# Kernel optimization log

Hardware: AMD Instinct MI355X
Metric: run time of the kernel (lower is better)

## Reference

```python
"""Hybrid decoder block: parallel multi-scale causal pooling mixer and native sparse attention (NSA),
merged by per-channel sigmoid gates (Griffin-style), followed by one output projection.

Inputs: x (BATCH, SEQ, D_MODEL) float32 plus per-layer parameters stacked over DEPTH.
Output: (BATCH, SEQ, D_MODEL) = final RMSNorm of the residual stream.
"""
import jax, jax.numpy as jnp
from jax import lax
import numpy as np

D_MODEL = 2048
BATCH = 1
SEQ = 8192
DEPTH = 1

POOL_WIDTH = D_MODEL // 2
POOL_WINDOWS = (2, 4, 8, 16)
N_POOL_GROUPS = len(POOL_WINDOWS)
POOL_GROUP = POOL_WIDTH // N_POOL_GROUPS
N_Q_HEADS = 16
N_KV_HEADS = 4
GROUP = N_Q_HEADS // N_KV_HEADS
HEAD_DIM = D_MODEL // N_Q_HEADS
NSA_WIDTH = N_Q_HEADS * HEAD_DIM
KV_WIDTH = N_KV_HEADS * HEAD_DIM
CMP_BLOCK = 32
CMP_STRIDE = 16
CMP_HIDDEN = 2 * HEAD_DIM
SEL_BLOCK = 64
N_SEL = 16
WINDOW = 512
Q_BLOCK = 128
ROPE_THETA = 10000.0
EPS = 1e-6
NEG = -1e30
FORCE = 1e6
N_BRANCHES = 2
IN_SPLITS = (POOL_WIDTH, POOL_WIDTH, NSA_WIDTH, KV_WIDTH, KV_WIDTH, KV_WIDTH, KV_WIDTH,
             KV_WIDTH, KV_WIDTH, NSA_WIDTH, 3 * N_Q_HEADS)
D_IN = sum(IN_SPLITS)


def rmsnorm(x, w):
    xf = x.astype(jnp.float32)
    y = xf * lax.rsqrt(jnp.mean(xf * xf, axis=-1, keepdims=True) + EPS)
    return (y * w.astype(jnp.float32)).astype(x.dtype)


def rope(x, pos):
    half = HEAD_DIM // 2
    inv = ROPE_THETA ** (-jnp.arange(half, dtype=jnp.float32) / half)
    ang = pos.astype(jnp.float32)[:, None] * inv[None, :]
    cos = jnp.cos(ang)[None, :, None, :]
    sin = jnp.sin(ang)[None, :, None, :]
    xf = x.astype(jnp.float32)
    x1, x2 = xf[..., :half], xf[..., half:]
    return jnp.concatenate([x1 * cos - x2 * sin, x2 * cos + x1 * sin], axis=-1).astype(x.dtype)


def pool_mixer(u, mix, scale):
    b, s, _ = u.shape
    ug = u.reshape(b, s, N_POOL_GROUPS, POOL_GROUP)
    uf = ug.astype(jnp.float32)
    c = jnp.pad(jnp.cumsum(uf, axis=1), ((0, 0), (1, 0), (0, 0), (0, 0)))
    t = np.arange(s)
    win = np.array(POOL_WINDOWS)
    lo = np.maximum(t[:, None] + 1 - win[None, :], 0)
    cnt = jnp.asarray(np.minimum(t[:, None] + 1, win[None, :]).astype(np.float32))
    c_lo = c[:, lo, np.arange(N_POOL_GROUPS)[None, :]]
    mean = (c[:, 1:] - c_lo) / cnt[None, :, :, None]
    pooled = (mean - uf).astype(u.dtype)
    z = jnp.einsum("bsgc,gcd->bsgd", pooled, mix).reshape(b, s, POOL_WIDTH)
    return z * scale


def compress(kraw, pe, w1, w2):
    s = kraw.shape[1]
    n_cmp = (s - CMP_BLOCK) // CMP_STRIDE + 1
    idx = np.arange(n_cmp)[:, None] * CMP_STRIDE + np.arange(CMP_BLOCK)[None, :]
    kb = kraw[:, idx] + pe[None, None, :, None, :]
    hdn = jax.nn.silu(jnp.einsum("bnlhd,ldf->bnhf", kb, w1))
    return jnp.einsum("bnhf,fe->bnhe", hdn, w2)


def nsa_attention(q, kc, vc, ks, vs, kw, vw, gates):
    b, s = q.shape[0], q.shape[1]
    n_cmp = kc.shape[1]
    n_blk = s // SEL_BLOCK
    n_sel = min(N_SEL, n_blk)
    scale = HEAD_DIM ** -0.5
    cmp_end = jnp.arange(n_cmp) * CMP_STRIDE + CMP_BLOCK - 1
    ratio = SEL_BLOCK // CMP_STRIDE
    sub = CMP_BLOCK // CMP_STRIDE
    sel_idx = (np.arange(n_blk)[:, None, None] * ratio + np.arange(ratio)[None, :, None]
               - np.arange(sub)[None, None, :]).reshape(n_blk, ratio * sub)
    sel_valid = jnp.asarray((sel_idx >= 0) & (sel_idx < n_cmp))
    sel_idx = np.clip(sel_idx, 0, n_cmp - 1)
    ks_blk = ks.reshape(b, n_blk, SEL_BLOCK, N_KV_HEADS, HEAD_DIM).transpose(0, 3, 1, 2, 4)
    vs_blk = vs.reshape(b, n_blk, SEL_BLOCK, N_KV_HEADS, HEAD_DIM).transpose(0, 3, 1, 2, 4)
    kw_pad = jnp.pad(kw, ((0, 0), (WINDOW, 0), (0, 0), (0, 0)))
    vw_pad = jnp.pad(vw, ((0, 0), (WINDOW, 0), (0, 0), (0, 0)))
    gather = jax.vmap(jax.vmap(lambda kt, ix: kt[ix]))
    jblk = jnp.arange(n_blk)

    def block(i):
        s0 = i * Q_BLOCK
        qb = lax.dynamic_slice_in_dim(q, s0, Q_BLOCK, axis=1)
        gb = lax.dynamic_slice_in_dim(gates, s0, Q_BLOCK, axis=1)
        tpos = s0 + jnp.arange(Q_BLOCK)
        sc = jnp.einsum("bqhgd,bnhd->bhgqn", qb, kc, preferred_element_type=jnp.float32) * scale
        cvalid = cmp_end[None, :] <= tpos[:, None]
        p_c = jnp.where(cvalid, jax.nn.softmax(jnp.where(cvalid, sc, NEG), axis=-1), 0.0)
        o_c = jnp.einsum("bhgqn,bnhe->bqhge", p_c.astype(vc.dtype), vc)
        imp_c = p_c.sum(axis=2)
        imp = jnp.where(sel_valid, imp_c[..., sel_idx], 0.0).sum(-1)
        jt = (tpos // SEL_BLOCK)[:, None]
        forced = (jblk[None, :] == 0) | (jblk[None, :] == jt) | (jblk[None, :] == jt - 1)
        imp = jnp.where(forced, FORCE, imp)
        imp = jnp.where(jblk[None, :] > jt, NEG, imp)
        _, top = lax.top_k(imp, n_sel)
        kg = gather(ks_blk, top)
        vg = gather(vs_blk, top)
        kpos = top[..., None] * SEL_BLOCK + jnp.arange(SEL_BLOCK)
        svalid = kpos <= tpos[None, None, :, None, None]
        ss = jnp.einsum("bqhgd,bhqnld->bhgqnl", qb, kg, preferred_element_type=jnp.float32) * scale
        ss = jnp.where(svalid[:, :, None], ss, NEG)
        p_s = jax.nn.softmax(ss.reshape(ss.shape[:4] + (-1,)), axis=-1).reshape(ss.shape)
        o_s = jnp.einsum("bhgqnl,bhqnle->bqhge", p_s.astype(vg.dtype), vg)
        kwb = lax.dynamic_slice_in_dim(kw_pad, s0, WINDOW + Q_BLOCK, axis=1)
        vwb = lax.dynamic_slice_in_dim(vw_pad, s0, WINDOW + Q_BLOCK, axis=1)
        wpos = s0 - WINDOW + jnp.arange(WINDOW + Q_BLOCK)
        diff = tpos[:, None] - wpos[None, :]
        wvalid = (diff >= 0) & (diff < WINDOW) & (wpos[None, :] >= 0)
        sw = jnp.einsum("bqhgd,bkhd->bhgqk", qb, kwb, preferred_element_type=jnp.float32) * scale
        p_w = jax.nn.softmax(jnp.where(wvalid, sw, NEG), axis=-1)
        o_w = jnp.einsum("bhgqk,bkhe->bqhge", p_w.astype(vwb.dtype), vwb)
        return gb[..., 0:1] * o_c + gb[..., 1:2] * o_s + gb[..., 2:3] * o_w

    out = lax.map(block, jnp.arange(s // Q_BLOCK))
    return out.transpose(1, 0, 2, 3, 4, 5).reshape(b, s, NSA_WIDTH)


def setup_inputs(seed: int = 0) -> dict:
    key = jax.random.key(seed)
    ks = jax.random.split(key, 20)
    f32 = jnp.float32
    nrm = lambda k, shape, fan: jax.random.normal(k, shape, f32) * (fan ** -0.5)
    L = DEPTH
    return {
        "x": jax.random.normal(ks[0], (BATCH, SEQ, D_MODEL), f32),
        "norm_w": 1.0 + 0.05 * jax.random.normal(ks[1], (L, D_MODEL), f32),
        "w_in": nrm(ks[2], (L, D_MODEL, D_IN), D_MODEL),
        "pool_mix": nrm(ks[3], (L, N_POOL_GROUPS, POOL_GROUP, POOL_GROUP), POOL_GROUP),
        "pool_scale": 1.0 + 0.1 * jax.random.normal(ks[4], (L, POOL_WIDTH), f32),
        "cmp_pe_k": 0.1 * jax.random.normal(ks[5], (L, CMP_BLOCK, HEAD_DIM), f32),
        "cmp_w1_k": nrm(ks[6], (L, CMP_BLOCK, HEAD_DIM, CMP_HIDDEN), CMP_BLOCK * HEAD_DIM),
        "cmp_w2_k": nrm(ks[7], (L, CMP_HIDDEN, HEAD_DIM), CMP_HIDDEN),
        "cmp_pe_v": 0.1 * jax.random.normal(ks[8], (L, CMP_BLOCK, HEAD_DIM), f32),
        "cmp_w1_v": nrm(ks[9], (L, CMP_BLOCK, HEAD_DIM, CMP_HIDDEN), CMP_BLOCK * HEAD_DIM),
        "cmp_w2_v": nrm(ks[10], (L, CMP_HIDDEN, HEAD_DIM), CMP_HIDDEN),
        "w_pool_out": nrm(ks[11], (L, POOL_WIDTH, D_MODEL), POOL_WIDTH),
        "w_nsa_out": nrm(ks[12], (L, NSA_WIDTH, D_MODEL), NSA_WIDTH),
        "w_merge": nrm(ks[13], (L, D_MODEL, N_BRANCHES * D_MODEL), D_MODEL),
        "b_merge": 0.01 * jax.random.normal(ks[14], (L, N_BRANCHES * D_MODEL), f32),
        "w_out": nrm(ks[15], (L, D_MODEL, D_MODEL), D_MODEL),
        "final_norm_w": 1.0 + 0.05 * jax.random.normal(ks[16], (D_MODEL,), f32),
    }


def reference(x, norm_w, w_in, pool_mix, pool_scale, cmp_pe_k, cmp_w1_k, cmp_w2_k,
              cmp_pe_v, cmp_w1_v, cmp_w2_v, w_pool_out, w_nsa_out, w_merge, b_merge,
              w_out, final_norm_w):
    b, s, _ = x.shape
    pos = jnp.arange(s)
    n_cmp = (s - CMP_BLOCK) // CMP_STRIDE + 1
    cmp_pos = jnp.arange(n_cmp) * CMP_STRIDE + CMP_BLOCK - 1
    split_at = np.cumsum(IN_SPLITS)[:-1].tolist()
    for layer in range(DEPTH):
        h = rmsnorm(x, norm_w[layer])
        proj = h @ w_in[layer]
        (u_pool, g_pool, q, kc_raw, vc_raw, k_sel, v_sel, k_win, v_win,
         g_nsa, g_br) = jnp.split(proj, split_at, axis=-1)
        y_pool = pool_mixer(u_pool, pool_mix[layer], pool_scale[layer]) * jax.nn.silu(g_pool)
        y_a = y_pool @ w_pool_out[layer]
        heads = lambda t, n: t.reshape(b, s, n, HEAD_DIM)
        qh = rope(heads(q, N_Q_HEADS), pos).reshape(b, s, N_KV_HEADS, GROUP, HEAD_DIM)
        kc = rope(compress(heads(kc_raw, N_KV_HEADS), cmp_pe_k[layer], cmp_w1_k[layer],
                           cmp_w2_k[layer]), cmp_pos)
        vc = compress(heads(vc_raw, N_KV_HEADS), cmp_pe_v[layer], cmp_w1_v[layer], cmp_w2_v[layer])
        ksh = rope(heads(k_sel, N_KV_HEADS), pos)
        kwh = rope(heads(k_win, N_KV_HEADS), pos)
        gates = jax.nn.sigmoid(g_br).reshape(b, s, N_KV_HEADS, GROUP, 3)
        o_nsa = nsa_attention(qh, kc, vc, ksh, heads(v_sel, N_KV_HEADS), kwh,
                              heads(v_win, N_KV_HEADS), gates)
        y_b = (o_nsa * jax.nn.silu(g_nsa)) @ w_nsa_out[layer]
        gm = jax.nn.sigmoid(h @ w_merge[layer] + b_merge[layer]).reshape(b, s, N_BRANCHES, D_MODEL)
        merged = gm[:, :, 0] * y_a + gm[:, :, 1] * y_b
        x = x + merged @ w_out[layer]
    return rmsnorm(x, final_norm_w)
```

## Files before the change

### kernel.hip

```cpp
#include <hip/hip_runtime.h>
#include <cstdio>
#include <cstdint>

#define LAS __attribute__((address_space(3)))
#define GAS __attribute__((address_space(1)))
typedef unsigned short bf16_t;
typedef short bf16x8 __attribute__((ext_vector_type(8)));
typedef short s16x4 __attribute__((ext_vector_type(4)));
typedef float f32x4 __attribute__((ext_vector_type(4)));
typedef float f32x16 __attribute__((ext_vector_type(16)));
typedef unsigned u32x4 __attribute__((ext_vector_type(4)));
typedef unsigned u32x2 __attribute__((ext_vector_type(2)));
typedef float f32x2_t __attribute__((ext_vector_type(2)));
typedef __bf16 bf16x2_t __attribute__((ext_vector_type(2)));

#ifndef EXP_QKT2
#define EXP_QKT2 0
#endif
#ifndef DUP_PHASE
#define DUP_PHASE -1
#endif
#ifndef N_LAUNCHES_PER_PHASE
#define N_LAUNCHES_PER_PHASE 0
#endif
// ... 702 lines not shown
}
__device__ __forceinline__ void pack_p(const f32x16& p0, const f32x16& p1, bf16x8& pa0, bf16x8& pa1, bf16x8& pa2, bf16x8& pa3) {
#define PK4(P, B_, OUT) do { unsigned a0 = cvtpk_a(P[B_+0], P[B_+1]), a1 = cvtpk_a(P[B_+2], P[B_+3]);                          \
        unsigned b0 = cvtpk_a(P[B_+4], P[B_+5]), b1 = cvtpk_a(P[B_+6], P[B_+7]);                                             \
        auto r0 = __builtin_amdgcn_permlane32_swap(a0, b0, false, false); auto r1 = __builtin_amdgcn_permlane32_swap(a1, b1, false, false); \
        u32x4 w = {r0[0], r1[0], r0[1], r1[1]}; OUT = __builtin_bit_cast(bf16x8, w); } while (0)
    PK4(p0, 0, pa0); PK4(p0, 8, pa1); PK4(p1, 0, pa2); PK4(p1, 8, pa3);
#undef PK4
}
__device__ __forceinline__ void qkt(f32x16& p0, f32x16& p1, const LAS unsigned char* K_buf, int r32, int hi, const bf16x8* qr) {
    p0 = f32x16{}; p1 = f32x16{};
    const LAS unsigned char* kb[4];
#pragma unroll
    for (int dd = 0; dd < 4; ++dd) kb[dd] = K_buf + KSWZ(r32, (dd * 16 + hi * 8) * 2);
#define KLD(F, d0) do { const LAS unsigned char* a_ = kb[(d0) & 3] + ((d0) >> 2) * 128; F##0 = *(const LAS bf16x8*)(a_); F##1 = *(const LAS bf16x8*)(a_ + 32 * 256); \
        const LAS unsigned char* c_ = kb[((d0) + 1) & 3] + (((d0) + 1) >> 2) * 128; F##2 = *(const LAS bf16x8*)(c_); F##3 = *(const LAS bf16x8*)(c_ + 32 * 256); } while (0)
#define KMM(F, d0) do { p0 = __builtin_amdgcn_mfma_f32_32x32x16_bf16(F##0, qr[d0], p0, 0, 0, 0); p1 = __builtin_amdgcn_mfma_f32_32x32x16_bf16(F##1, qr[d0], p1, 0, 0, 0); \
        p0 = __builtin_amdgcn_mfma_f32_32x32x16_bf16(F##2, qr[(d0) + 1], p0, 0, 0, 0); p1 = __builtin_amdgcn_mfma_f32_32x32x16_bf16(F##3, qr[(d0) + 1], p1, 0, 0, 0); } while (0)
    bf16x8 fa0, fa1, fa2, fa3, fb0, fb1, fb2, fb3;
    KLD(fa, 0); KLD(fb, 2); SBAR();
    KMM(fa, 0); KLD(fa, 4); SBAR();
    KMM(fb, 2); KLD(fb, 6); SBAR();
    KMM(fa, 4); SBAR();
    KMM(fb, 6);
#undef KLD
#undef KMM
}
struct VF8 { s16x4 l0, h0, l1, h1, l2, h2, l3, h3; };
#define TRRD(dst, off) asm volatile("ds_read_b64_tr_b16 %0, %1 offset:%2" : "=&v"(dst) : "v"(vb0), "i"(off) : "memory")
__device__ __forceinline__ void pv_read0(VF8& f, int vb0) {
    constexpr int b_ = v_rd_off(0, 0, 0);
    TRRD(f.l0, b_); TRRD(f.h0, b_ + 2048); TRRD(f.l1, b_ + 4096); TRRD(f.h1, b_ + 6144); TRRD(f.l2, b_ + 8192); TRRD(f.h2, b_ + 10240); TRRD(f.l3, b_ + 12288); TRRD(f.h3, b_ + 14336);
}
__device__ __forceinline__ void pv_tile(f32x16* o, int vb0, bf16x8 pa0, bf16x8 pa1, bf16x8 pa2, bf16x8 pa3, VF8& f) {
#define PV_MM(d0, l0, h0, l1, h1, l2, h2, l3, h3) do { \
        o[d0] = __builtin_amdgcn_mfma_f32_32x32x16_bf16(pa0, (bf16x8){l0[0], l0[1], l0[2], l0[3], h0[0], h0[1], h0[2], h0[3]}, o[d0], 0, 0, 0);   \
        o[d0] = __builtin_amdgcn_mfma_f32_32x32x16_bf16(pa1, (bf16x8){l1[0], l1[1], l1[2], l1[3], h1[0], h1[1], h1[2], h1[3]}, o[d0], 0, 0, 0);   \
        o[d0] = __builtin_amdgcn_mfma_f32_32x32x16_bf16(pa2, (bf16x8){l2[0], l2[1], l2[2], l2[3], h2[0], h2[1], h2[2], h2[3]}, o[d0], 0, 0, 0);   \
        o[d0] = __builtin_amdgcn_mfma_f32_32x32x16_bf16(pa3, (bf16x8){l3[0], l3[1], l3[2], l3[3], h3[0], h3[1], h3[2], h3[3]}, o[d0], 0, 0, 0); } while (0)
#define PV_D0(d0) do { s16x4 l0, l1, l2, l3, h0, h1, h2, h3; constexpr int b_ = v_rd_off(d0, 0, 0); \
        TRRD(l0, b_); TRRD(h0, b_ + 2048); TRRD(l1, b_ + 4096); TRRD(h1, b_ + 6144); TRRD(l2, b_ + 8192); TRRD(h2, b_ + 10240); TRRD(l3, b_ + 12288); TRRD(h3, b_ + 14336); \
        asm volatile("s_waitcnt lgkmcnt(0)" ::: "memory"); SBAR(); PV_MM(d0, l0, h0, l1, h1, l2, h2, l3, h3); } while (0)
    asm volatile("s_waitcnt lgkmcnt(0)" ::: "memory"); SBAR(); PV_MM(0, f.l0, f.h0, f.l1, f.h1, f.l2, f.h2, f.l3, f.h3);
    PV_D0(1); PV_D0(2); PV_D0(3);
#undef PV_D0
#undef PV_MM
}
#undef TRRD

enum { M_C1 = 0, M_C2 = 1, M_S = 2, M_W = 3 };
struct Stage { bf16x8 k0, k1, v0, v1; };
__device__ __forceinline__ void stage_load(Stage& sg, const bf16_t* Kp, const bf16_t* Vp, int ld, int j, bool hasv) {
    const int tid = otid(), sr = tid >> 4, sc = (tid & 15) * 8; const size_t k0_ = (size_t)j * 64;
    sg.k0 = *(const bf16x8*)(Kp + (k0_ + sr) * ld + sc); sg.k1 = *(const bf16x8*)(Kp + (k0_ + 32 + sr) * ld + sc);
    if (hasv) { sg.v0 = *(const bf16x8*)(Vp + (k0_ + sr) * ld + sc); sg.v1 = *(const bf16x8*)(Vp + (k0_ + 32 + sr) * ld + sc); }
}
struct RowState { float m, l; };
template <int MODE>
__device__ __forceinline__ void attn_pass(LAS unsigned char* lds, const bf16_t* Kp, const bf16_t* Vp, int ld, int j_lo, int j_hi, const bf16x8* qr, int t, int Tq, const u32x4 sel,
                                          RowState& st, float invl, f32x16* o, bool do_imp, Stage& sg) {
    constexpr bool HASV = MODE != M_C1;
    const int tid = otid(), wid = __builtin_amdgcn_readfirstlane(tid >> 6), lane = tid & 63, r32 = lane & 31, hi = lane >> 5;
    LAS unsigned char* V_lds = lds + L_V; LAS unsigned char* K_lds = lds + L_K;
    LAS float* wsf = (LAS float*)(lds + L_WS) + wid * 64; LAS float* al_l = wsf + 32;
    const int sr = tid >> 4, sc = (tid & 15) * 8, vst0 = v_st(sr, sc), vst1 = v_st(32 + sr, sc), kws = KSWZ(sr, sc * 2);
    const int vb0 = (int)(uintptr_t)V_lds + v_rd_base(lane);
    const int NT = j_hi - j_lo;
#define st_k0 sg.k0
#define st_k1 sg.k1
#define st_v0 sg.v0
#define st_v1 sg.v1
    float m_reg = st.m, l_reg = st.l;
#define SLOAD(j) do { const size_t k0_ = (size_t)(j) * 64; st_k0 = *(const bf16x8*)(Kp + (k0_ + sr) * ld + sc); st_k1 = *(const bf16x8*)(Kp + (k0_ + 32 + sr) * ld + sc); \
        if (HASV) { st_v0 = *(const bf16x8*)(Vp + (k0_ + sr) * ld + sc); st_v1 = *(const bf16x8*)(Vp + (k0_ + 32 + sr) * ld + sc); } } while (0)
#define SWRITE(kof, vof) do { *(LAS bf16x8*)(K_lds + (kof) + kws) = st_k0; *(LAS bf16x8*)(K_lds + (kof) + kws + 32 * 256) = st_k1; \
        if (HASV) { *(LAS bf16x8*)(V_lds + (vof) + vst0) = st_v0; *(LAS bf16x8*)(V_lds + (vof) + vst1) = st_v1; } } while (0)
    const bool late = HASV && wid >= 4;
    bf16x8 pa0, pa1, pa2, pa3;
    SWRITE(0, 0);
    __syncthreads();
    int kof = 0, vof = 0, vprev = 0;
    for (int idx = 0; idx < NT; ++idx) {
        const int j = j_lo + idx, kb = j * 64;
        if (idx + 1 < NT) SLOAD(j + 1);
        if (HASV && late && idx > 0) { SBAR(); VF8 vf; pv_read0(vf, vb0 + vprev); pv_tile(o, vb0 + vprev, pa0, pa1, pa2, pa3, vf); SBAR(); }
        f32x16 p0, p1; qkt(p0, p1, K_lds + kof, r32, hi, qr);
        VF8 vfe; if (HASV && !late) { SBAR(); pv_read0(vfe, vb0 + vof); SBAR(); }
#if EXP_QKT2
        asm volatile("" : "+v"(p0), "+v"(p1)); SBAR(); qkt(p0, p1, K_lds + kof, r32, hi, qr);
#endif
        if (MODE == M_C1 || MODE == M_C2) { const int nmax1 = ((t - 31) >> 4) + 1; mask_range(p0, p1, kb + 4 * hi, (unsigned)(nmax1 > 0 ? nmax1 : 0)); }
        else if (MODE == M_S) { if (j == Tq) mask_range(p0, p1, kb + 4 * hi, (unsigned)(t + 1));
                                else { const unsigned w_ = (j >> 5) == 0 ? sel.x : (j >> 5) == 1 ? sel.y : (j >> 5) == 2 ? sel.z : sel.w; mask_row(p0, p1, ((w_ >> (j & 31)) & 1u) != 0u); } }
        else { if (j == Tq || j + 8 <= Tq) mask_range(p0, p1, kb + 4 * hi - (t - 511), 512u); }
        if (MODE == M_C1) { const float pmax = rowmax32(p0, p1); const float mn = fmaxf(m_reg, pmax); const float alpha = __builtin_amdgcn_exp2f((m_reg - mn) * C2); m_reg = mn;
            const float mnL = -mn * C2;
#pragma unroll
            for (int r = 0; r < 16; ++r) { p0[r] = __builtin_amdgcn_exp2f(fmaf(p0[r], C2, mnL)); p1[r] = __builtin_amdgcn_exp2f(fmaf(p1[r], C2, mnL)); }
            l_reg = l_reg * alpha + rowsum32(p0, p1); }
        else if (MODE == M_C2) { const float mnL = -m_reg * C2;
#pragma unroll
            for (int r = 0; r < 16; ++r) { p0[r] = __builtin_amdgcn_exp2f(fmaf(p0[r], C2, mnL)) * invl; p1[r] = __builtin_amdgcn_exp2f(fmaf(p1[r], C2, mnL)) * invl; }
            if (do_imp) { LAS unsigned* imp = (LAS unsigned*)(lds + L_IMP) + ((wid & 1) * 32 + r32) * IMP_LD + 16 * j + hi;
#pragma unroll
                for (int k = 0; k < 4; ++k) {
                    { const float e_ = p0[4 * k + 3], a_ = 2.f * (p0[4 * k] + p0[4 * k + 1] + p0[4 * k + 2]) + e_;
                      LADD(imp + 2 * k, (unsigned)(a_ * 67108864.f + 0.5f)); LADD(imp + 2 * k + 1, (unsigned)(e_ * 67108864.f + 0.5f)); }
                    { const float e_ = p1[4 * k + 3], a_ = 2.f * (p1[4 * k] + p1[4 * k + 1] + p1[4 * k + 2]) + e_;
                      LADD(imp + 8 + 2 * k, (unsigned)(a_ * 67108864.f + 0.5f)); LADD(imp + 8 + 2 * k + 1, (unsigned)(e_ * 67108864.f + 0.5f)); } } }
            pack_p(p0, p1, pa0, pa1, pa2, pa3); }
        else { const float pmax = rowmax32(p0, p1); float mn, alpha;
            if (__builtin_expect(__all((pmax - m_reg) * SCALE <= THR), 1)) { mn = m_reg; alpha = 1.f; }
            else { mn = fmaxf(m_reg, pmax); alpha = __builtin_amdgcn_exp2f((m_reg - mn) * C2); m_reg = mn; }
            const float mnL = -mn * C2;
#pragma unroll
            for (int r = 0; r < 16; ++r) { p0[r] = __builtin_amdgcn_exp2f(fmaf(p0[r], C2, mnL)); p1[r] = __builtin_amdgcn_exp2f(fmaf(p1[r], C2, mnL)); }
            l_reg = l_reg * alpha + rowsum32(p0, p1);
            pack_p(p0, p1, pa0, pa1, pa2, pa3);
            if (__any(alpha < 1.f)) { if (hi == 0) al_l[r32] = alpha; asm volatile("s_waitcnt lgkmcnt(0)" ::: "memory");
#pragma unroll
                for (int d_ = 0; d_ < 4; ++d_)
#pragma unroll
                    for (int r = 0; r < 16; ++r) o[d_][r] *= al_l[crow(r, hi)]; } }
        if (HASV && !late) { SBAR(); pv_tile(o, vb0 + vof, pa0, pa1, pa2, pa3, vfe); }
        const int kn = kof ^ SHM_K, vn = (vof == 2 * SHM_V) ? 0 : vof + SHM_V;
        if (idx + 1 < NT) { SWRITE(kn, vn); }
        __syncthreads();
        vprev = vof; kof = kn; vof = vn;
    }
    if (HASV) { if (late) { SBAR(); VF8 vf; pv_read0(vf, vb0 + vprev); pv_tile(o, vb0 + vprev, pa0, pa1, pa2, pa3, vf); } __syncthreads(); }
    st.m = m_reg; st.l = l_reg;
#undef SLOAD
#undef SWRITE
#undef st_k0
#undef st_k1
#undef st_v0
#undef st_v1
}

typedef int v8i __attribute__((ext_vector_type(8)));
struct Stage8 { u32x4 k, v; };
constexpr int SHM8 = 8192;
constexpr float THR8 = 0.5f;
__device__ __forceinline__ f32x16 mfma8(v8i a, v8i b, f32x16 c) { return __builtin_amdgcn_mfma_scale_f32_32x32x64_f8f6f4(a, b, c, 0, 0, 0, 0x7F7F7F7F, 0, 0x7F7F7F7F); }
__device__ __forceinline__ int k8_off(int key, int c) { return key * 128 + ((c ^ ((key >> 1) & 7)) << 4); }
__device__ __forceinline__ int v8_off(int d, int c) { return d * 64 + ((c ^ ((d >> 2) & 3)) << 4); }
__device__ __forceinline__ void stage_load8(Stage8& sg, const unsigned char* K8h, const unsigned char* V8Th, int j) {
    const int tid = otid();
    sg.k = *(const u32x4*)(K8h + (size_t)(64 * j + (tid >> 3)) * 512 + (tid & 7) * 16); sg.v = *(const u32x4*)(V8Th + (size_t)j * 8192 + tid * 16);
}
__device__ __forceinline__ v8i ld_v8i(const LAS unsigned char* a, const LAS unsigned char* b) { const u32x4 x = *(const LAS u32x4*)a, y = *(const LAS u32x4*)b; return (v8i){(int)x.x, (int)x.y, (int)x.z, (int)x.w, (int)y.x, (int)y.y, (int)y.z, (int)y.w}; }
template <int MODE>
__device__ __forceinline__ void attn_pass8(LAS unsigned char* lds, const unsigned char* K8h, const unsigned char* V8Th, int j_lo, int j_hi, const v8i* qf, int t, int Tq, const u32x4 sel,
                                           RowState& st, f32x16* o, Stage8& sg) {
    const int tid = otid(), wid = __builtin_amdgcn_readfirstlane(tid >> 6), lane = tid & 63, r32 = lane & 31, hi = lane >> 5;
    LAS unsigned char* V_lds = lds + L_V; LAS unsigned char* K_lds = lds + L_K;
    LAS float* wsf = (LAS float*)(lds + L_WS) + wid * 64; LAS float* al_l = wsf + 32;
    const int kws = k8_off(tid >> 3, tid & 7), vws = v8_off(tid >> 2, tid & 3);
    const int NT = j_hi - j_lo;
    float m_reg = st.m, l_reg = st.l;
#define SLOAD8(j) stage_load8(sg, K8h, V8Th, (j))
#define SWRITE8(kof, vof) do { *(LAS u32x4*)(K_lds + (kof) + kws) = sg.k; *(LAS u32x4*)(V_lds + (vof) + vws) = sg.v; } while (0)
    const bool late = wid >= 4;
    v8i pa;
    SWRITE8(0, 0);
    __syncthreads();
    int kof = 0, vof = 0, vprev = 0;
#define PV8(vo) do { const LAS unsigned char* vb_ = V_lds + (vo);                                                                      \
        _Pragma("unroll") for (int d0 = 0; d0 < 4; ++d0) { const int d_ = d0 * 32 + r32;                                               \
            o[d0] = mfma8(pa, ld_v8i(vb_ + v8_off(d_, 2 * hi), vb_ + v8_off(d_, 2 * hi + 1)), o[d0]); } } while (0)
    for (int idx = 0; idx < NT; ++idx) {
        const int j = j_lo + idx, kb = j * 64;
        if (idx + 1 < NT) SLOAD8(j + 1);
        if (late && idx > 0) { SBAR(); PV8(vprev); SBAR(); }
        f32x16 p0 = f32x16{}, p1 = f32x16{};
        { const LAS unsigned char* kb_ = K_lds + kof;
#pragma unroll
          for (int ks = 0; ks < 2; ++ks) {
              p0 = mfma8(ld_v8i(kb_ + k8_off(r32, 4 * ks + 2 * hi), kb_ + k8_off(r32, 4 * ks + 2 * hi + 1)), qf[ks], p0);
              p1 = mfma8(ld_v8i(kb_ + k8_off(32 + r32, 4 * ks + 2 * hi), kb_ + k8_off(32 + r32, 4 * ks + 2 * hi + 1)), qf[ks], p1); } }
        if (MODE == M_S) { if (j == Tq) mask_range(p0, p1, kb + 4 * hi, (unsigned)(t + 1));
                           else { const unsigned w_ = (j >> 5) == 0 ? sel.x : (j >> 5) == 1 ? sel.y : (j >> 5) == 2 ? sel.z : sel.w; mask_row(p0, p1, ((w_ >> (j & 31)) & 1u) != 0u); } }
        else { if (j == Tq || j + 8 <= Tq) mask_range(p0, p1, kb + 4 * hi - (t - 511), 512u); }
        { const float pmax = rowmax32(p0, p1); float mn, alpha;
          if (__builtin_expect(__all((pmax - m_reg) * SCALE <= THR8), 1)) { mn = m_reg; alpha = 1.f; }
          else { mn = fmaxf(m_reg, pmax); alpha = __builtin_amdgcn_exp2f((m_reg - mn) * C2); m_reg = mn; }
          const float mnL = 8.0f - mn * C2;
#pragma unroll
          for (int r = 0; r < 16; ++r) { p0[r] = __builtin_amdgcn_exp2f(fmaf(p0[r], C2, mnL)); p1[r] = __builtin_amdgcn_exp2f(fmaf(p1[r], C2, mnL)); }
          l_reg = l_reg * alpha + rowsum32(p0, p1);
          if (late && idx > 0) { }
#pragma unroll
          for (int q = 0; q < 4; ++q) { pa[q] = (int)cvt4_fp8(p0[4 * q], p0[4 * q + 1], p0[4 * q + 2], p0[4 * q + 3]); pa[4 + q] = (int)cvt4_fp8(p1[4 * q], p1[4 * q + 1], p1[4 * q + 2], p1[4 * q + 3]); }
          if (__any(alpha < 1.f)) { if (hi == 0) al_l[r32] = alpha; asm volatile("s_waitcnt lgkmcnt(0)" ::: "memory");
#pragma unroll
              for (int d_ = 0; d_ < 4; ++d_)
#pragma unroll
                  for (int r = 0; r < 16; ++r) o[d_][r] *= al_l[crow(r, hi)]; } }
        if (!late) { SBAR(); PV8(vof); }
        const int kn = kof ^ SHM8, vn = (vof == 2 * SHM8) ? 0 : vof + SHM8;
        if (idx + 1 < NT) { SWRITE8(kn, vn); }
        __syncthreads();
        vprev = vof; kof = kn; vof = vn;
    }
    if (late) { SBAR(); PV8(vprev); }
    __syncthreads();
    st.m = m_reg; st.l = l_reg;
#undef PV8
#undef SLOAD8
#undef SWRITE8
}

template <int MODE>
__device__ __forceinline__ void branch_out(LAS unsigned char* lds, const f32x16* o, float rowscale, bf16_t* onsa_w, const bf16_t* gn_w) {
    const int tid = otid(), wid = __builtin_amdgcn_readfirstlane(tid >> 6), lane = tid & 63, r32 = lane & 31, hi = lane >> 5;
    LAS float* li_l = (LAS float*)(lds + L_WS) + wid * 64;
    if (hi == 0) li_l[r32] = rowscale; asm volatile("s_waitcnt lgkmcnt(0)" ::: "memory");
    LAS unsigned* stg = (LAS unsigned*)(lds + wid * 8192);
#pragma unroll
    for (int r = 0; r < 16; ++r) { const int orow = crow(r, hi); const float sc = li_l[orow];
#pragma unroll
        for (int d0 = 0; d0 < 4; ++d0) { const float v = o[d0][r] * sc; const float vn = dpp_x1f(v);
            if ((r32 & 1) == 0) stg[orow * 64 + d0 * 16 + (r32 >> 1)] = cvtpk(v, vn); } }
    asm volatile("s_waitcnt lgkmcnt(0)" ::: "memory");
    u32x4 val[8], prev[8], gq[8];
#pragma unroll
    for (int i = 0; i < 8; ++i) val[i] = *(const LAS u32x4*)(stg + (i * 4 + (lane >> 4)) * 64 + (lane & 15) * 4);
    int rb = lane >> 4; asm volatile("" : "+v"(rb));
    bf16_t* gp_ = onsa_w + (size_t)rb * 2048 + (lane & 15) * 8; const bf16_t* gg_ = gn_w + (size_t)rb * 2048 + (lane & 15) * 8;
    if (MODE >= 1) {
#pragma unroll
        for (int i = 0; i < 8; ++i) prev[i] = *(const u32x4*)(gp_ + (size_t)i * 4 * 2048); }
    if (MODE == 2) {
#pragma unroll
        for (int i = 0; i < 8; ++i) gq[i] = *(const u32x4*)(gg_ + (size_t)i * 4 * 2048); }
#pragma unroll
    for (int i = 0; i < 8; ++i) { u32x4 w = val[i];
        if (MODE >= 1) { f32x4 a0, a1, b0, b1; unpack8(val[i], a0, a1); unpack8(prev[i], b0, b1); a0 = a0 + b0; a1 = a1 + b1;
            if (MODE == 2) { f32x4 g0, g1; unpack8(gq[i], g0, g1); a0 = a0 * g0; a1 = a1 * g1; }
            w = pack8(a0, a1); }
        *(u32x4*)(gp_ + (size_t)i * 4 * 2048) = w; }
    __syncthreads();
}

__device__ __forceinline__ void attn_unit(LAS unsigned char* lds, unsigned char* ws, int h, int Tq) {
    const int tid = otid(), wid = __builtin_amdgcn_readfirstlane(tid >> 6), lane = tid & 63, r32 = lane & 31, hi = lane >> 5;
    const int g = wid >> 1, tl = (wid & 1) * 32 + r32, t = Tq * 64 + tl, hq = 4 * h + g;
    const bf16_t* Q = (const bf16_t*)(ws + WS_Q); const bf16_t* GBR = (const bf16_t*)(ws + WS_GBR);
    bf16_t* onsa_w = (bf16_t*)(ws + WS_ONSA) + (size_t)(Tq * 64 + (wid & 1) * 32) * 2048 + hq * 128; const bf16_t* gn_w = (const bf16_t*)(ws + WS_GN) + (size_t)(Tq * 64 + (wid & 1) * 32) * 2048 + hq * 128;
    bf16x8 qr[8];
#pragma unroll
    for (int d0 = 0; d0 < 8; ++d0) qr[d0] = *(const bf16x8*)(Q + (size_t)t * 2048 + hq * 128 + d0 * 16 + hi * 8);
    const float g_c = bf2f(GBR[(size_t)t * 256 + hq * 3 + 0]), g_s = bf2f(GBR[(size_t)t * 256 + hq * 3 + 1]), g_w = bf2f(GBR[(size_t)t * 256 + hq * 3 + 2]);
    const bool big = Tq >= 16;
    LAS unsigned* IMP = (LAS unsigned*)(lds + L_IMP);
    if (big) { for (int i = tid; i < 64 * IMP_LD; i += 512) IMP[i] = 0u; }
    const u32x4 nosel = {0u, 0u, 0u, 0u};
    f32x16 o[4]; Stage sg;
    {
        const bf16_t* Kc = (const bf16_t*)(ws + WS_KC) + (size_t)h * 512 * 128; const bf16_t* Vc = (const bf16_t*)(ws + WS_VC) + (size_t)h * 512 * 128;
        const int ntc = ((4 * Tq + 2) >> 6) + 1;
        RowState stc{-1e30f, 0.f};
        stage_load(sg, Kc, Vc, 128, 0, false);
        attn_pass<M_C1>(lds, Kc, Vc, 128, 0, ntc, qr, t, Tq, nosel, stc, 0.f, o, false, sg);
        stage_load(sg, Kc, Vc, 128, 0, true);
        const float invl = stc.l > 0.f ? 1.0f / stc.l : 0.f;
#pragma unroll
        for (int d = 0; d < 4; ++d) o[d] = f32x16{};
        attn_pass<M_C2>(lds, Kc, Vc, 128, 0, ntc, qr, t, Tq, nosel, stc, invl, o, big, sg);
        branch_out<0>(lds, o, g_c, onsa_w, gn_w);
    }
    {
        LAS unsigned short* SELM = (LAS unsigned short*)(lds + L_SELM);
        int tok = tid >> 3, sub = tid & 7; asm volatile("" : "+v"(tok), "+v"(sub));
        unsigned bits = 0u;
        if (big) {
            unsigned kv[16];
#pragma unroll
            for (int e = 0; e < 16; ++e) { const int j = sub * 16 + e; const unsigned v = IMP[tok * IMP_LD + j]; kv[e] = (j >= 1 && j <= Tq - 2) ? v + 1u : 0u; }
            for (int round = 0; round < 13; ++round) {
                unsigned bv = kv[0]; int bj = 0;
#pragma unroll
                for (int e = 1; e < 16; ++e) { const bool gt = kv[e] > bv; bv = gt ? kv[e] : bv; bj = gt ? e : bj; }
                bj += sub * 16;
#pragma unroll
                for (int st_ = 0; st_ < 3; ++st_) { const unsigned ov = st_ == 0 ? dpp_x1(bv) : st_ == 1 ? dpp_x2(bv) : dpp_m8(bv); const int oj = (int)(st_ == 0 ? dpp_x1((unsigned)bj) : st_ == 1 ? dpp_x2((unsigned)bj) : dpp_m8((unsigned)bj));
                    const bool take = (ov > bv) || (ov == bv && oj < bj); bv = take ? ov : bv; bj = take ? oj : bj; }
                const int we = (bv != 0u && (bj >> 4) == sub) ? (bj & 15) : -1;
#pragma unroll
                for (int e = 0; e < 16; ++e) { const bool hit = (we == e); bits |= hit ? (1u << e) : 0u; kv[e] = hit ? 0u : kv[e]; }
            }
#pragma unroll
            for (int e = 0; e < 16; ++e) { const int j = sub * 16 + e; if (j == 0 || j == Tq - 1 || j == Tq) bits |= 1u << e; }
        } else {
#pragma unroll
            for (int e = 0; e < 16; ++e) { const int j = sub * 16 + e; if (j <= Tq) bits |= 1u << e; }
        }
        SELM[tok * 8 + sub] = (unsigned short)bits;
        __syncthreads();
    }
    const u32x4 sel = *(const LAS u32x4*)(lds + L_SELM + tl * 16);
    v8i qf[2];
    { const unsigned char* q8 = ws + WS_Q8 + (size_t)t * 2048 + hq * 128 + 32 * hi;
#pragma unroll
      for (int ks = 0; ks < 2; ++ks) { const u32x4 x = *(const u32x4*)(q8 + 64 * ks), y = *(const u32x4*)(q8 + 64 * ks + 16); qf[ks] = (v8i){(int)x.x, (int)x.y, (int)x.z, (int)x.w, (int)y.x, (int)y.y, (int)y.z, (int)y.w}; } }
    const unsigned char* K8S = ws + WS_K8S + h * 128; const unsigned char* V8TS = ws + WS_V8TS + (size_t)h * 128 * 8192;
    const unsigned char* K8W = ws + WS_K8W + h * 128; const unsigned char* V8TW = ws + WS_V8TW + (size_t)h * 128 * 8192;
    Stage8 s8;
    {
        RowState sts{-1e30f, 0.f};
#pragma unroll
        for (int d = 0; d < 4; ++d) o[d] = f32x16{};
        stage_load8(s8, K8S, V8TS, 0);
        attn_pass8<M_S>(lds, K8S, V8TS, 0, Tq + 1, qf, t, Tq, sel, sts, o, s8);
        stage_load8(s8, K8W, V8TW, Tq >= 8 ? Tq - 8 : 0);
        branch_out<1>(lds, o, sts.l > 0.f ? g_s / sts.l : 0.f, onsa_w, gn_w);
    }
    {
        RowState stw{-1e30f, 0.f};
#pragma unroll
        for (int d = 0; d < 4; ++d) o[d] = f32x16{};
        attn_pass8<M_W>(lds, K8W, V8TW, Tq >= 8 ? Tq - 8 : 0, Tq + 1, qf, t, Tq, sel, stw, o, s8);
        branch_out<2>(lds, o, stw.l > 0.f ? g_w / stw.l : 0.f, onsa_w, gn_w);
    }
}
#undef KSWZ
#undef SBAR
}

constexpr int NPHASE = 8;
__global__ void __launch_bounds__(NWAVES * 64, 2) mega_fwd(Args args) {
    extern __shared__ __attribute__((aligned(16))) unsigned char lds[];
    Frame F;
    F.lds = (LAS unsigned char*)lds;
    F.tid = threadIdx.x; F.lane = F.tid & 63; F.wave = __builtin_amdgcn_readfirstlane(F.tid >> 6);
    F.G = gridDim.x; { const int bx = blockIdx.x; F.vcu = (F.G % 8 == 0) ? (bx % 8) * (F.G / 8) + bx / 8 : bx; }
    volatile LAS unsigned* MISC = (volatile LAS unsigned*)(F.lds + MISC_OFF);
    unsigned char* ws = args.ws;
    for (int u = F.tid; u < (LDS_BYTES - LDSCTL_OFF) / 4; u += NWAVES * 64) ((LAS unsigned*)(F.lds + LDSCTL_OFF))[u] = 0u;
    __syncthreads();
    XcdBarrier bar; bar.bar = (unsigned*)(ws + WS_CTL) + CW_BAR; bar.x = 0; bar.st = nullptr;
#if !N_LAUNCHES_PER_PHASE
    bar = xcd_barrier_post((unsigned*)(ws + WS_CTL) + CW_BAR, MISC + 8);
#endif
    const int lo = args.ph_lo, hi = args.ph_hi;
#define IN(k) (lo <= (k) && (k) < hi && (F.tid = otid(), F.lane = F.tid & 63, true))
#define SEAM(k) do { if (IN(k) && IN((k) + 1)) xcd_barrier(bar); } while (0)
    bf16_t* const GM = (bf16_t*)args.out;

    for (int rep_ = 0; rep_ < (DUP_PHASE == 0 ? 2 : 1); ++rep_) if (IN(0)) { if (rep_) xcd_barrier(bar); p0_prologue(F, args); } SEAM(0);
    for (int rep_ = 0; rep_ < (DUP_PHASE == 1 ? 2 : 1); ++rep_) if (IN(1)) { if (rep_) xcd_barrier(bar);
        pg8::Gemm g{(const bf16_t*)(ws + WS_H), (const bf16_t*)(ws + WS_WCAT), 2048, 2048, 2048};
        pg8::StaticOrder So; So.init(S, NCAT, F.G, (int)blockIdx.x);
        EpiInProj E{ws, GM, args.in[14]};
        pg8::AddrAffine AD{(size_t)256 * 2048 * 2, (size_t)256 * 2048 * 2};
        pg8::gemm_phase<EpiInProj, true>(F.lds, g, So, E, AD);
        { const int nun = (So.nwg + F.G - 1) / F.G, full = So.nwg - (nun - 1) * F.G;
          const int base = full < F.G ? full : 0; if ((int)blockIdx.x >= base) p1_late_weights(F, args, ((int)blockIdx.x - base) * NWAVES + F.wave, (F.G - base) * NWAVES); }
    } SEAM(1);
    for (int rep_ = 0; rep_ < (DUP_PHASE == 2 ? 2 : 1); ++rep_) if (IN(2)) { if (rep_) xcd_barrier(bar);
        pg8::Gemm g{(const bf16_t*)(ws + WS_KCR), (const bf16_t*)(ws + WS_W1KT), 2048, 4096, 4096 / NSPLIT};
        pg8::StaticOrder So; So.init(16 * 256, NSPLIT * 256, F.G, (int)blockIdx.x);
        EpiSlab E{(float*)(ws + WS_SLAB)};
        pg8::AddrCmp AD{(4096 / NSPLIT) / 64};
        pg8::gemm_phase<EpiSlab, false>(F.lds, g, So, E, AD);
        { const int base = F.G > So.nwg ? So.nwg : 0; if ((int)blockIdx.x >= base) { p2_ypool(F, ws, args.in[4], ((int)blockIdx.x - base) * NWAVES + F.wave, (F.G - base) * NWAVES); p2_vt8(F, ws, ((int)blockIdx.x - base) * NWAVES + F.wave, (F.G - base) * NWAVES); } }
        if (blockIdx.x == F.G - 1) { const float* b1p = (const float*)(ws + WS_B1P); float* b1 = (float*)(ws + WS_B1); const int t = F.tid; float s = 0.f;
            for (int c = 0; c < 64; ++c) s += b1p[((t >> 8) * 64 + c) * 256 + (t & 255)];
            b1[t] = s; }
    } SEAM(2);
    for (int rep_ = 0; rep_ < (DUP_PHASE == 3 ? 2 : 1); ++rep_) if (IN(3)) { if (rep_) xcd_barrier(bar);
        p3_compress2(F, ws, (int)blockIdx.x, F.G);
    } SEAM(3);
    for (int rep_ = 0; rep_ < (DUP_PHASE == 5 ? 2 : 1); ++rep_) if (IN(5)) { if (rep_) xcd_barrier(bar);
        for (int p = F.vcu; p < 256; p += F.G) {
#pragma unroll 1
            for (int i = 0; i < 2; ++i) { const int h = p >> 6, x = p & 63; nsa::attn_unit(F.lds, ws, h, i ? x : 127 - x); } }
    } SEAM(5);
    for (int rep_ = 0; rep_ < (DUP_PHASE == 6 ? 2 : 1); ++rep_) if (IN(6)) { if (rep_) xcd_barrier(bar);
        pg8::Gemm ga{(const bf16_t*)(ws + WS_H + 16 * MiB), (const bf16_t*)(ws + WS_WPOT), 1024, 1024, 1024};
        pg8::Gemm gb{(const bf16_t*)(ws + WS_ONSA), (const bf16_t*)(ws + WS_WNOT), 2048, 2048, 2048};
        pg8::StaticOrder So; So.init(S, 2048, F.G, (int)blockIdx.x);
        EpiYaYb E{EpiYa{(bf16_t*)(ws + WS_YAG), GM}, EpiYb{(bf16_t*)(ws + WS_H), (const bf16_t*)(ws + WS_YAG), GM}};
        pg8::gemm_phase2<EpiYaYb>(F.lds, ga, gb, So, E);
    } SEAM(6);
    for (int rep_ = 0; rep_ < (DUP_PHASE == 7 ? 2 : 1); ++rep_) if (IN(7)) { if (rep_) xcd_barrier(bar);
        pg8::Gemm g{(const bf16_t*)(ws + WS_H), (const bf16_t*)(ws + WS_WOT), 2048, 2048, 2048}; pg8::AddrAffine AD{(size_t)256 * 2048 * 2, (size_t)256 * 2048 * 2};
        pg8::StaticOrder So; So.init(S, 2048, F.G, (int)blockIdx.x);
        EpiOut E{args.out, args.in[0], (float*)(ws + WS_SSQ), args.in[16], (unsigned*)(ws + WS_CTL), F.lds};
        pg8::gemm_phase<EpiOut, true>(F.lds, g, So, E, AD);
    }
#undef IN
#undef SEAM
}

extern "C" void kernel_launch(void* const* d_in, const int* in_sizes, int n_in, void* d_out, int out_size, void* d_ws, size_t ws_size, hipStream_t stream) {
    static int grid = 0;
    if (grid == 0) {
        if (n_in != 17 || in_sizes[0] != S * DM || out_size != S * DM || ws_size < WS_END) { fprintf(stderr, "kernel_launch: unexpected shapes (n_in %d, in0 %d, out %d, ws %zu); nothing launched\n", n_in, n_in > 0 ? in_sizes[0] : -1, out_size, ws_size); grid = -1; return; }
        int dev = 0, cus = 0;
        if (hipGetDevice(&dev) != hipSuccess || hipDeviceGetAttribute(&cus, hipDeviceAttributeMultiprocessorCount, dev) != hipSuccess) { fprintf(stderr, "kernel_launch: device query failed\n"); grid = -1; return; }
        if (hipFuncSetAttribute((const void*)mega_fwd, hipFuncAttributeMaxDynamicSharedMemorySize, LDS_BYTES) != hipSuccess) { fprintf(stderr, "kernel_launch: hipFuncSetAttribute failed\n"); grid = -1; return; }
        (void)hipGetLastError();
        grid = cus;
    }
    if (grid < 0) return;
    (void)hipMemsetAsync((char*)d_ws + WS_CTL, 0, CTL_BYTES, stream);
    Args a{};
    for (int i = 0; i < 17; ++i) a.in[i] = (const float*)d_in[i];
    a.out = (float*)d_out; a.ws = (unsigned char*)d_ws;
#if N_LAUNCHES_PER_PHASE
    for (int p = 0; p < NPHASE; ++p) { a.ph_lo = p; a.ph_hi = p + 1; hipLaunchKernelGGL(mega_fwd, dim3(grid), dim3(NWAVES * 64), LDS_BYTES, stream, a); }
#else
    a.ph_lo = 0; a.ph_hi = NPHASE;
    hipLaunchKernelGGL(mega_fwd, dim3(grid), dim3(NWAVES * 64), LDS_BYTES, stream, a);
#endif
}
```

Baseline: 1.037 ms.

## Compute FP8 attention row sums via MFMA and double-buffer K/V prefetch

```diff
diff --git a/kernel.hip b/kernel.hip
--- a/kernel.hip
+++ b/kernel.hip
@@ -878,73 +878,70 @@
 __device__ __forceinline__ v8i ld_v8i(const LAS unsigned char* a, const LAS unsigned char* b) { const u32x4 x = *(const LAS u32x4*)a, y = *(const LAS u32x4*)b; return (v8i){(int)x.x, (int)x.y, (int)x.z, (int)x.w, (int)y.x, (int)y.y, (int)y.z, (int)y.w}; }
 template <int MODE>
 __device__ __forceinline__ void attn_pass8(LAS unsigned char* lds, const unsigned char* K8h, const unsigned char* V8Th, int j_lo, int j_hi, const v8i* qf, int t, int Tq, const u32x4 sel,
-                                           RowState& st, f32x16* o, Stage8& sg) {
+                                           RowState& st, f32x16* o, f32x16& ol, Stage8& sg0) {
     const int tid = otid(), wid = __builtin_amdgcn_readfirstlane(tid >> 6), lane = tid & 63, r32 = lane & 31, hi = lane >> 5;
     LAS unsigned char* V_lds = lds + L_V; LAS unsigned char* K_lds = lds + L_K;
     LAS float* wsf = (LAS float*)(lds + L_WS) + wid * 64; LAS float* al_l = wsf + 32;
     const int kws = k8_off(tid >> 3, tid & 7), vws = v8_off(tid >> 2, tid & 3);
     const int NT = j_hi - j_lo;
-    float m_reg = st.m, l_reg = st.l;
-#define SLOAD8(j) stage_load8(sg, K8h, V8Th, (j))
-#define SWRITE8(kof, vof) do { *(LAS u32x4*)(K_lds + (kof) + kws) = sg.k; *(LAS u32x4*)(V_lds + (vof) + vws) = sg.v; } while (0)
+    float m_reg = st.m;
+#define SWRITE8(SG, kof, vof) do { *(LAS u32x4*)(K_lds + (kof) + kws) = (SG).k; *(LAS u32x4*)(V_lds + (vof) + vws) = (SG).v; } while (0)
     const bool late = wid >= 4;
-    v8i pa;
-    SWRITE8(0, 0);
+    v8i pa; Stage8 sg1;
+    const v8i ones = {0x38383838, 0x38383838, 0x38383838, 0x38383838, 0x38383838, 0x38383838, 0x38383838, 0x38383838};
+    SWRITE8(sg0, 0, 0);
     __syncthreads();
+    if (NT > 1) stage_load8(sg1, K8h, V8Th, j_lo + 1);
     int kof = 0, vof = 0, vprev = 0;
 #define PV8(vo) do { const LAS unsigned char* vb_ = V_lds + (vo);                                                                      \
         _Pragma("unroll") for (int d0 = 0; d0 < 4; ++d0) { const int d_ = d0 * 32 + r32;                                               \
-            o[d0] = mfma8(pa, ld_v8i(vb_ + v8_off(d_, 2 * hi), vb_ + v8_off(d_, 2 * hi + 1)), o[d0]); } } while (0)
-    for (int idx = 0; idx < NT; ++idx) {
-        const int j = j_lo + idx, kb = j * 64;
-        if (idx + 1 < NT) SLOAD8(j + 1);
-        if (late && idx > 0) { SBAR(); PV8(vprev); SBAR(); }
-        f32x16 p0 = f32x16{}, p1 = f32x16{};
-        { const LAS unsigned char* kb_ = K_lds + kof;
-#pragma unroll
-          for (int ks = 0; ks < 2; ++ks) {
-              p0 = mfma8(ld_v8i(kb_ + k8_off(r32, 4 * ks + 2 * hi), kb_ + k8_off(r32, 4 * ks + 2 * hi + 1)), qf[ks], p0);
-              p1 = mfma8(ld_v8i(kb_ + k8_off(32 + r32, 4 * ks + 2 * hi), kb_ + k8_off(32 + r32, 4 * ks + 2 * hi + 1)), qf[ks], p1); } }
-        if (MODE == M_S) { if (j == Tq) mask_range(p0, p1, kb + 4 * hi, (unsigned)(t + 1));
-                           else { const unsigned w_ = (j >> 5) == 0 ? sel.x : (j >> 5) == 1 ? sel.y : (j >> 5) == 2 ? sel.z : sel.w; mask_row(p0, p1, ((w_ >> (j & 31)) & 1u) != 0u); } }
-        else { if (j == Tq || j + 8 <= Tq) mask_range(p0, p1, kb + 4 * hi - (t - 511), 512u); }
-        { const float pmax = rowmax32(p0, p1); float mn, alpha;
-          if (__builtin_expect(__all((pmax - m_reg) * SCALE <= THR8), 1)) { mn = m_reg; alpha = 1.f; }
-          else { mn = fmaxf(m_reg, pmax); alpha = __builtin_amdgcn_exp2f((m_reg - mn) * C2); m_reg = mn; }
-          const float mnL = 8.0f - mn * C2;
-#pragma unroll
-          for (int r = 0; r < 16; ++r) { p0[r] = __builtin_amdgcn_exp2f(fmaf(p0[r], C2, mnL)); p1[r] = __builtin_amdgcn_exp2f(fmaf(p1[r], C2, mnL)); }
-          l_reg = l_reg * alpha + rowsum32(p0, p1);
-          if (late && idx > 0) { }
-#pragma unroll
-          for (int q = 0; q < 4; ++q) { pa[q] = (int)cvt4_fp8(p0[4 * q], p0[4 * q + 1], p0[4 * q + 2], p0[4 * q + 3]); pa[4 + q] = (int)cvt4_fp8(p1[4 * q], p1[4 * q + 1], p1[4 * q + 2], p1[4 * q + 3]); }
-          if (__any(alpha < 1.f)) { if (hi == 0) al_l[r32] = alpha; asm volatile("s_waitcnt lgkmcnt(0)" ::: "memory");
-#pragma unroll
-              for (int d_ = 0; d_ < 4; ++d_)
-#pragma unroll
-                  for (int r = 0; r < 16; ++r) o[d_][r] *= al_l[crow(r, hi)]; } }
-        if (!late) { SBAR(); PV8(vof); }
-        const int kn = kof ^ SHM8, vn = (vof == 2 * SHM8) ? 0 : vof + SHM8;
-        if (idx + 1 < NT) { SWRITE8(kn, vn); }
-        __syncthreads();
-        vprev = vof; kof = kn; vof = vn;
-    }
+            o[d0] = mfma8(pa, ld_v8i(vb_ + v8_off(d_, 2 * hi), vb_ + v8_off(d_, 2 * hi + 1)), o[d0]); }                                \
+        ol = mfma8(pa, ones, ol); } while (0)
+#define TILE8(idx, SGL, SGW) do { const int j = j_lo + (idx), kb = j * 64;                                                               \
+        if ((idx) + 2 < NT) stage_load8(SGL, K8h, V8Th, j + 2);                                                                        \
+        if (late && (idx) > 0) { SBAR(); PV8(vprev); SBAR(); }                                                                         \
+        f32x16 p0 = f32x16{}, p1 = f32x16{};                                                                                           \
+        { const LAS unsigned char* kb_ = K_lds + kof;                                                                                  \
+          _Pragma("unroll") for (int ks = 0; ks < 2; ++ks) {                                                                           \
+              p0 = mfma8(ld_v8i(kb_ + k8_off(r32, 4 * ks + 2 * hi), kb_ + k8_off(r32, 4 * ks + 2 * hi + 1)), qf[ks], p0);               \
+              p1 = mfma8(ld_v8i(kb_ + k8_off(32 + r32, 4 * ks + 2 * hi), kb_ + k8_off(32 + r32, 4 * ks + 2 * hi + 1)), qf[ks], p1); } } \
+        bool rowkeep = true;                                                                                                           \
+        if (MODE == M_S) { if (j == Tq) mask_range(p0, p1, kb + 4 * hi, (unsigned)(t + 1));                                             \
+                           else { const unsigned w_ = (j >> 5) == 0 ? sel.x : (j >> 5) == 1 ? sel.y : (j >> 5) == 2 ? sel.z : sel.w; rowkeep = ((w_ >> (j & 31)) & 1u) != 0u; } } \
+        else { if (j == Tq || j + 8 <= Tq) mask_range(p0, p1, kb + 4 * hi - (t - 511), 512u); }                                          \
+        { float pmax = rowmax32(p0, p1); if (MODE == M_S) pmax = rowkeep ? pmax : -__builtin_inff(); float mn, alpha;                  \
+          if (__builtin_expect(__all((pmax - m_reg) * SCALE <= THR8), 1)) { mn = m_reg; alpha = 1.f; }                                 \
+          else { mn = fmaxf(m_reg, pmax); alpha = __builtin_amdgcn_exp2f((m_reg - mn) * C2); m_reg = mn; }                             \
+          float mnL = 8.0f - mn * C2;                                                                                                  \
+          if (MODE == M_S) mnL = rowkeep ? mnL : -__builtin_inff();                                                                    \
+          _Pragma("unroll") for (int r = 0; r < 16; ++r) { p0[r] = __builtin_amdgcn_exp2f(fmaf(p0[r], C2, mnL)); p1[r] = __builtin_amdgcn_exp2f(fmaf(p1[r], C2, mnL)); } \
+          _Pragma("unroll") for (int q = 0; q < 4; ++q) { pa[q] = (int)cvt4_fp8(p0[4 * q], p0[4 * q + 1], p0[4 * q + 2], p0[4 * q + 3]); pa[4 + q] = (int)cvt4_fp8(p1[4 * q], p1[4 * q + 1], p1[4 * q + 2], p1[4 * q + 3]); } \
+          if (__any(alpha < 1.f)) { if (hi == 0) al_l[r32] = alpha; asm volatile("s_waitcnt lgkmcnt(0)" ::: "memory");                 \
+              _Pragma("unroll") for (int r = 0; r < 16; ++r) { const float a_ = al_l[crow(r, hi)]; o[0][r] *= a_; o[1][r] *= a_; o[2][r] *= a_; o[3][r] *= a_; ol[r] *= a_; } } } \
+        if (!late) { SBAR(); PV8(vof); }                                                                                               \
+        const int kn = kof ^ SHM8, vn = (vof == 2 * SHM8) ? 0 : vof + SHM8;                                                            \
+        if ((idx) + 1 < NT) { SWRITE8(SGW, kn, vn); }                                                                                  \
+        __syncthreads();                                                                                                               \
+        vprev = vof; kof = kn; vof = vn; } while (0)
+    int idx = 0;
+    for (; idx + 1 < NT; idx += 2) { TILE8(idx, sg0, sg1); TILE8(idx + 1, sg1, sg0); }
+    if (idx < NT) TILE8(idx, sg0, sg1);
     if (late) { SBAR(); PV8(vprev); }
     __syncthreads();
-    st.m = m_reg; st.l = l_reg;
+    st.m = m_reg;
+#undef TILE8
 #undef PV8
-#undef SLOAD8
 #undef SWRITE8
 }
 
-template <int MODE>
-__device__ __forceinline__ void branch_out(LAS unsigned char* lds, const f32x16* o, float rowscale, bf16_t* onsa_w, const bf16_t* gn_w) {
+template <int MODE, bool USE_OL>
+__device__ __forceinline__ void branch_out(LAS unsigned char* lds, const f32x16* o, float rowscale, bf16_t* onsa_w, const bf16_t* gn_w, const f32x16 ol) {
     const int tid = otid(), wid = __builtin_amdgcn_readfirstlane(tid >> 6), lane = tid & 63, r32 = lane & 31, hi = lane >> 5;
     LAS float* li_l = (LAS float*)(lds + L_WS) + wid * 64;
     if (hi == 0) li_l[r32] = rowscale; asm volatile("s_waitcnt lgkmcnt(0)" ::: "memory");
     LAS unsigned* stg = (LAS unsigned*)(lds + wid * 8192);
 #pragma unroll
-    for (int r = 0; r < 16; ++r) { const int orow = crow(r, hi); const float sc = li_l[orow];
+    for (int r = 0; r < 16; ++r) { const int orow = crow(r, hi); float sc = li_l[orow]; if (USE_OL) sc = ol[r] > 0.f ? sc * __builtin_amdgcn_rcpf(ol[r]) : 0.f;
 #pragma unroll
         for (int d0 = 0; d0 < 4; ++d0) { const float v = o[d0][r] * sc; const float vn = dpp_x1f(v);
             if ((r32 & 1) == 0) stg[orow * 64 + d0 * 16 + (r32 >> 1)] = cvtpk(v, vn); } }
@@ -994,7 +991,7 @@
 #pragma unroll
         for (int d = 0; d < 4; ++d) o[d] = f32x16{};
         attn_pass<M_C2>(lds, Kc, Vc, 128, 0, ntc, qr, t, Tq, nosel, stc, invl, o, big, sg);
-        branch_out<0>(lds, o, g_c, onsa_w, gn_w);
+        branch_out<0, false>(lds, o, g_c, onsa_w, gn_w, f32x16{});
     }
     {
         LAS unsigned short* SELM = (LAS unsigned short*)(lds + L_SELM);
@@ -1037,17 +1034,19 @@
         RowState sts{-1e30f, 0.f};
 #pragma unroll
         for (int d = 0; d < 4; ++d) o[d] = f32x16{};
+        f32x16 ol = f32x16{};
         stage_load8(s8, K8S, V8TS, 0);
-        attn_pass8<M_S>(lds, K8S, V8TS, 0, Tq + 1, qf, t, Tq, sel, sts, o, s8);
+        attn_pass8<M_S>(lds, K8S, V8TS, 0, Tq + 1, qf, t, Tq, sel, sts, o, ol, s8);
         stage_load8(s8, K8W, V8TW, Tq >= 8 ? Tq - 8 : 0);
-        branch_out<1>(lds, o, sts.l > 0.f ? g_s / sts.l : 0.f, onsa_w, gn_w);
+        branch_out<1, true>(lds, o, g_s, onsa_w, gn_w, ol);
     }
     {
         RowState stw{-1e30f, 0.f};
 #pragma unroll
         for (int d = 0; d < 4; ++d) o[d] = f32x16{};
-        attn_pass8<M_W>(lds, K8W, V8TW, Tq >= 8 ? Tq - 8 : 0, Tq + 1, qf, t, Tq, sel, stw, o, s8);
-        branch_out<2>(lds, o, stw.l > 0.f ? g_w / stw.l : 0.f, onsa_w, gn_w);
+        f32x16 ol = f32x16{};
+        attn_pass8<M_W>(lds, K8W, V8TW, Tq >= 8 ? Tq - 8 : 0, Tq + 1, qf, t, Tq, sel, stw, o, ol, s8);
+        branch_out<2, true>(lds, o, g_w, onsa_w, gn_w, ol);
     }
 }
 #undef KSWZ
```

Result: no change. 1.024 ms (-1.2%).
